# Performance work log

Hardware: AMD Instinct MI355X
Metric: run time of the kernel (lower is better)

The kernel has to match this reference:

```python
import math
import jax, jax.numpy as jnp
from jax import lax

D_MODEL = 2048
BATCH = 16
SEQ = 2048
DEPTH = 2

CHUNK = 64
Q_BLOCK = 128
NORM_EPS = 1e-6
D_FF = ((8 * D_MODEL // 3 + 127) // 128) * 128

RET_WIDTH = D_MODEL // 2
RET_HEADS = 4
RET_HEAD_DIM = RET_WIDTH // RET_HEADS
RET_THETA = 10000.0

SSM_WIDTH = D_MODEL - RET_WIDTH
SSM_GROUP = 16
SSM_GROUPS = SSM_WIDTH // SSM_GROUP
SSM_STATE = 64
DT_MIN = 1e-3
DT_MAX = 1e-1

DIFF_HEAD_DIM = 128
DIFF_HEADS = D_MODEL // (2 * DIFF_HEAD_DIM)
ROPE_THETA = 500000.0
ROPE_FRAC = 4

N_EVEN = (DEPTH + 1) // 2
N_ODD = DEPTH // 2


def rms_norm(x, g):
    xf = x.astype(jnp.float32)
    y = xf * lax.rsqrt(jnp.mean(xf * xf, axis=-1, keepdims=True) + NORM_EPS)
    return (y * g.astype(jnp.float32)).astype(x.dtype)


def head_rms(x):
    xf = x.astype(jnp.float32)
    return (xf * lax.rsqrt(jnp.mean(xf * xf, axis=-1, keepdims=True) + NORM_EPS)).astype(x.dtype)


def swiglu(x, w_gate, w_up, w_down):
    return (jax.nn.silu(x @ w_gate) * (x @ w_up)) @ w_down


def rope_tables(seq, rot_dim, theta):
    inv = 1.0 / (theta ** (jnp.arange(0, rot_dim, 2, dtype=jnp.float32) / rot_dim))
    ang = jnp.arange(seq, dtype=jnp.float32)[:, None] * inv[None, :]
    return jnp.cos(ang), jnp.sin(ang)


def apply_rotary(x, cos, sin):
    half = cos.shape[-1]
    c = cos[:, None, :].astype(x.dtype)
    s = sin[:, None, :].astype(x.dtype)
    x1 = x[..., :half]
    x2 = x[..., half:2 * half]
    return jnp.concatenate([x1 * c - x2 * s, x2 * c + x1 * s, x[..., 2 * half:]], axis=-1)


def retention(q, k, v):
    b, s, h, d = q.shape
    nc = s // CHUNK
    dt = q.dtype
    log_g = jnp.log(1.0 - 2.0 ** (-5.0 - jnp.arange(h, dtype=jnp.float32)))
    idx = jnp.arange(CHUNK, dtype=jnp.float32)
    intra_decay = jnp.exp(log_g[:, None, None] * jnp.abs(idx[:, None] - idx[None, :])).astype(dt)
    q_decay = jnp.exp(log_g[None, :] * (idx[:, None] + 1.0)).astype(dt)[None, :, :, None]
    k_decay = jnp.exp(log_g[None, :] * (CHUNK - 1.0 - idx[:, None])).astype(dt)[None, :, :, None]
    chunk_decay = jnp.exp(log_g * CHUNK).astype(dt)[None, :, None, None]
    k = k * (d ** -0.5)
    qc = q.reshape(b, nc, CHUNK, h, d)
    kc = k.reshape(b, nc, CHUNK, h, d)
    vc = v.reshape(b, nc, CHUNK, h, d)
    scores = jnp.einsum('bnihd,bnjhd->bnhij', qc, kc) * intra_decay
    intra = jnp.einsum('bnhij,bnjhd->bnihd', scores, vc)

    def step(state, xs):
        q_i, k_i, v_i = xs
        inter = jnp.einsum('bihd,bhde->bihe', q_i * q_decay, state)
        state = state * chunk_decay + jnp.einsum('bjhd,bjhe->bhde', k_i * k_decay, v_i)
        return state, inter

    xs = (jnp.moveaxis(qc, 1, 0), jnp.moveaxis(kc, 1, 0), jnp.moveaxis(vc, 1, 0))
    _, inter = lax.scan(step, jnp.zeros((b, h, d, d), dt), xs)
    out = intra + jnp.moveaxis(inter, 0, 1)
    return out.reshape(b, s, h, d)


def s5_block(u, lam_re, lam_im, log_step, b_re, b_im, c_re, c_im, d_skip, w_glu, b_glu):
    bsz, s, _ = u.shape
    dt = u.dtype
    ug = u.reshape(bsz, s, SSM_GROUPS, SSM_GROUP)
    f32 = jnp.float32
    step = jnp.exp(log_step.astype(f32))[:, None]
    lr = lam_re.astype(f32)
    li = lam_im.astype(f32)
    mag = jnp.exp(lr * step)
    a_re = mag * jnp.cos(li * step)
    a_im = mag * jnp.sin(li * step)
    den = lr * lr + li * li
    nr = a_re - 1.0
    f_re = (nr * lr + a_im * li) / den
    f_im = (a_im * lr - nr * li) / den
    br = b_re.astype(f32)
    bi = b_im.astype(f32)
    bb_re = (f_re[..., None] * br - f_im[..., None] * bi).astype(dt)
    bb_im = (f_re[..., None] * bi + f_im[..., None] * br).astype(dt)
    x_re = jnp.einsum('bsgp,gnp->bsgn', ug, bb_re)
    x_im = jnp.einsum('bsgp,gnp->bsgn', ug, bb_im)
    shape = (1, s, SSM_GROUPS, SSM_STATE)
    a_re_s = jnp.broadcast_to(a_re.astype(dt)[None, None], shape)
    a_im_s = jnp.broadcast_to(a_im.astype(dt)[None, None], shape)

    def combine(left, right):
        ar1, ai1, br1, bi1 = left
        ar2, ai2, br2, bi2 = right
        return (ar1 * ar2 - ai1 * ai2,
                ar1 * ai2 + ai1 * ar2,
                ar2 * br1 - ai2 * bi1 + br2,
                ar2 * bi1 + ai2 * br1 + bi2)

    _, _, h_re, h_im = lax.associative_scan(combine, (a_re_s, a_im_s, x_re, x_im), axis=1)
    y = (jnp.einsum('bsgn,gpn->bsgp', h_re, c_re) - jnp.einsum('bsgn,gpn->bsgp', h_im, c_im))
    y = y.reshape(bsz, s, SSM_WIDTH) + d_skip * u
    z = jax.nn.gelu(y)
    return z * jax.nn.sigmoid(z @ w_glu + b_glu)


def retention_s5_mixer(h, w_in, w_out, lam_re, lam_im, log_step, b_re, b_im, c_re, c_im,
                       d_skip, w_glu, b_glu, ret_cos, ret_sin):
    b, s, _ = h.shape
    proj = h @ w_in
    q, k, v, g, u = jnp.split(proj, [RET_WIDTH, 2 * RET_WIDTH, 3 * RET_WIDTH, 4 * RET_WIDTH], axis=-1)
    q = apply_rotary(q.reshape(b, s, RET_HEADS, RET_HEAD_DIM), ret_cos, ret_sin)
    k = apply_rotary(k.reshape(b, s, RET_HEADS, RET_HEAD_DIM), ret_cos, ret_sin)
    v = v.reshape(b, s, RET_HEADS, RET_HEAD_DIM)
    y_a = head_rms(retention(q, k, v)).reshape(b, s, RET_WIDTH) * jax.nn.silu(g)
    y_b = s5_block(u, lam_re, lam_im, log_step, b_re, b_im, c_re, c_im, d_skip, w_glu, b_glu)
    return jnp.concatenate([y_a, y_b], axis=-1) @ w_out


def diff_attention(h, w_qkv, w_out, lq1, lk1, lq2, lk2, subln, cos, sin, lambda_init):
    b, s, _ = h.shape
    q, k, v = jnp.split(h @ w_qkv, 3, axis=-1)
    q = apply_rotary(q.reshape(b, s, 2 * DIFF_HEADS, DIFF_HEAD_DIM), cos, sin)
    k = apply_rotary(k.reshape(b, s, 2 * DIFF_HEADS, DIFF_HEAD_DIM), cos, sin)
    q = q.reshape(b, s, DIFF_HEADS, 2, DIFF_HEAD_DIM)
    k = k.reshape(b, s, DIFF_HEADS, 2, DIFF_HEAD_DIM)
    v = v.reshape(b, s, DIFF_HEADS, 2 * DIFF_HEAD_DIM)
    f32 = jnp.float32
    lam = (jnp.exp(jnp.sum(lq1.astype(f32) * lk1.astype(f32)))
           - jnp.exp(jnp.sum(lq2.astype(f32) * lk2.astype(f32))) + lambda_init)
    scale = DIFF_HEAD_DIM ** -0.5
    neg = jnp.finfo(f32).min
    outs = []
    for blk in range(s // Q_BLOCK):
        q0 = blk * Q_BLOCK
        kv_end = q0 + Q_BLOCK
        qb = q[:, q0:kv_end]
        kb = k[:, :kv_end]
        vb = v[:, :kv_end]
        sc = jnp.einsum('bqhcd,bkhcd->bhcqk', qb, kb).astype(f32) * scale
        q_chunk = jnp.arange(q0, kv_end) // CHUNK
        k_chunk = jnp.arange(kv_end) // CHUNK
        sc = jnp.where(q_chunk[:, None] >= k_chunk[None, :], sc, neg)
        p = jax.nn.softmax(sc, axis=-1)
        attn = p[:, :, 0] - lam * p[:, :, 1]
        outs.append(jnp.einsum('bhqk,bkhe->bqhe', attn.astype(v.dtype), vb))
    o = jnp.concatenate(outs, axis=1)
    o = rms_norm(o, subln) * (1.0 - lambda_init)
    return o.reshape(b, s, D_MODEL) @ w_out


def setup_inputs(seed: int = 0) -> dict:
    key = jax.random.key(seed)
    ks = jax.random.split(key, 32)
    f32 = jnp.float32
    D = D_MODEL

    def nrm(k, shape, scale):
        return jax.random.normal(k, shape, f32) * scale

    n_idx = jnp.arange(SSM_STATE, dtype=f32)
    return {
        "x": jax.random.normal(ks[0], (BATCH, SEQ, D), f32),
        "ffn_norm": 1.0 + nrm(ks[1], (DEPTH, 2, D), 0.01),
        "ffn_w_gate": nrm(ks[2], (DEPTH, 2, D, D_FF), D ** -0.5),
        "ffn_w_up": nrm(ks[3], (DEPTH, 2, D, D_FF), D ** -0.5),
        "ffn_w_down": nrm(ks[4], (DEPTH, 2, D_FF, D), D_FF ** -0.5),
        "mix_norm": 1.0 + nrm(ks[5], (DEPTH, D), 0.01),
        "ab_w_in": nrm(ks[6], (N_EVEN, D, 4 * RET_WIDTH + SSM_WIDTH), D ** -0.5),
        "ab_w_out": nrm(ks[7], (N_EVEN, RET_WIDTH + SSM_WIDTH, D), (RET_WIDTH + SSM_WIDTH) ** -0.5),
        "ssm_lambda_re": -0.5 + nrm(ks[8], (N_EVEN, SSM_GROUPS, SSM_STATE), 0.01),
        "ssm_lambda_im": math.pi * n_idx + nrm(ks[9], (N_EVEN, SSM_GROUPS, SSM_STATE), 0.01),
        "ssm_log_step": jax.random.uniform(ks[10], (N_EVEN, SSM_GROUPS), f32,
                                           math.log(DT_MIN), math.log(DT_MAX)),
        "ssm_b_re": nrm(ks[11], (N_EVEN, SSM_GROUPS, SSM_STATE, SSM_GROUP), (2 * SSM_GROUP) ** -0.5),
        "ssm_b_im": nrm(ks[12], (N_EVEN, SSM_GROUPS, SSM_STATE, SSM_GROUP), (2 * SSM_GROUP) ** -0.5),
        "ssm_c_re": nrm(ks[13], (N_EVEN, SSM_GROUPS, SSM_GROUP, SSM_STATE), SSM_STATE ** -0.5),
        "ssm_c_im": nrm(ks[14], (N_EVEN, SSM_GROUPS, SSM_GROUP, SSM_STATE), SSM_STATE ** -0.5),
        "ssm_d": nrm(ks[15], (N_EVEN, SSM_WIDTH), 1.0),
        "ssm_w_glu": nrm(ks[16], (N_EVEN, SSM_WIDTH, SSM_WIDTH), SSM_WIDTH ** -0.5),
        "ssm_b_glu": nrm(ks[17], (N_EVEN, SSM_WIDTH), 0.01),
        "c_w_qkv": nrm(ks[18], (N_ODD, D, 3 * D), D ** -0.5),
        "c_w_out": nrm(ks[19], (N_ODD, D, D), D ** -0.5),
        "c_lambda_q1": nrm(ks[20], (N_ODD, DIFF_HEAD_DIM), 0.1),
        "c_lambda_k1": nrm(ks[21], (N_ODD, DIFF_HEAD_DIM), 0.1),
        "c_lambda_q2": nrm(ks[22], (N_ODD, DIFF_HEAD_DIM), 0.1),
        "c_lambda_k2": nrm(ks[23], (N_ODD, DIFF_HEAD_DIM), 0.1),
        "c_subln": 1.0 + nrm(ks[24], (N_ODD, 2 * DIFF_HEAD_DIM), 0.01),
        "final_norm": 1.0 + nrm(ks[25], (D,), 0.01),
    }


def reference(x, ffn_norm, ffn_w_gate, ffn_w_up, ffn_w_down, mix_norm, ab_w_in, ab_w_out,
              ssm_lambda_re, ssm_lambda_im, ssm_log_step, ssm_b_re, ssm_b_im, ssm_c_re, ssm_c_im,
# ... rest of the reference not shown
```

## Files before the change

kernel.hip:

```cpp
#include <hip/hip_runtime.h>
#include <hip/hip_cooperative_groups.h>
#include <cstdio>
#include <cstdint>
namespace cg = cooperative_groups;

#define LAS __attribute__((address_space(3)))
typedef unsigned short bf16_t;
typedef unsigned long long u64_t;
constexpr float SSQ_FIX = 16777216.0f, SSQ_INV = 1.0f / 16777216.0f;
typedef short bf16x8 __attribute__((ext_vector_type(8)));
typedef short s16x4 __attribute__((ext_vector_type(4)));
typedef float f32x4 __attribute__((ext_vector_type(4)));
typedef float f32x2 __attribute__((ext_vector_type(2)));
typedef float f32x16 __attribute__((ext_vector_type(16)));
typedef unsigned u32x4 __attribute__((ext_vector_type(4)));
typedef unsigned u32x2 __attribute__((ext_vector_type(2)));

#ifndef MK_PER_PHASE
#define MK_PER_PHASE 0
#endif

constexpr int TT = 32768, SEQ = 2048, DM = 2048, DFF = 5504, NGU = 2 * DFF;
constexpr int PW = 5120, QW = 6144;
constexpr float EPS = 1e-6f;
// ... 320 lines not shown
#pragma unroll
                for (int m = 0; m < 4; ++m) zz[ai][m] = *(const u32x4*)(Z + (size_t)(row0 + ai * 128 + m * 16) * 1024 + col0 + bj * 128);
#pragma unroll
            for (int ai = 0; ai < 2; ++ai)
#pragma unroll
                for (int m = 0; m < 4; ++m) {
                    const int row = row0 + ai * 128 + m * 16;
                    const u32x4 z4 = zz[ai][m];
                    const f32x4 v0 = acc[ai][bj][m][0] + bv0, v1 = acc[ai][bj][m][1] + bv1;
                    u32x4 w;
                    w.x = cvt_pk_bf16(bflo(z4.x) * fast_sigmoid(v0[0]), bfhi(z4.x) * fast_sigmoid(v0[1]));
                    w.y = cvt_pk_bf16(bflo(z4.y) * fast_sigmoid(v0[2]), bfhi(z4.y) * fast_sigmoid(v0[3]));
                    w.z = cvt_pk_bf16(bflo(z4.z) * fast_sigmoid(v1[0]), bfhi(z4.z) * fast_sigmoid(v1[1]));
                    w.w = cvt_pk_bf16(bflo(z4.w) * fast_sigmoid(v1[2]), bfhi(z4.w) * fast_sigmoid(v1[3]));
                    *(u32x4*)(Y + (size_t)row * DM + 1024 + col0 + bj * 128) = w;
                }
        }
    }
};

template <class Epi>
__device__ __forceinline__ void run_gemm(LAS unsigned char* lds, const bf16_t* A, const bf16_t* Bt, int M, int N, int K, const Epi E, int wgm = 8) {
    pg8::Gemm g{A, Bt, M, N, K}; pg8::StaticOrder S; S.init(M, N, (int)gridDim.x, (int)blockIdx.x, wgm);
    pg8::gemm_phase<Epi, pg8::StaticOrder, true, true>(lds, g, S, E);
}

__device__ __forceinline__ void conv_matrix(const float* __restrict__ W, bf16_t* __restrict__ WT, int K, int N, int mode, const float* __restrict__ gain, LAS float* scr, int gw, int NGW, int lane) {
    const int nblk = N / 64, nitems = (K / 64) * nblk;
    for (int item = gw; item < nitems; item += NGW) {
        const int kb = item / nblk, nb = item % nblk, k0 = 64 * kb, n0 = 64 * nb;
        const float gv = gain ? gain[k0 + lane] : 1.0f;
        const float* wp = W + (size_t)k0 * N + n0 + lane;
#pragma unroll
        for (int i = 0; i < 64; ++i) { const float v = wp[(size_t)i * N];
            scr[i * 65 + lane] = v * __builtin_bit_cast(float, __builtin_amdgcn_readlane(__builtin_bit_cast(int, gv), i)); }
        asm volatile("s_waitcnt lgkmcnt(0)" ::: "memory");
        const int c = lane & 7, ns = lane >> 3;
        const int rbase = (mode == 0) ? n0 : ((n0 >> 7) * 256 + (n0 & 127) + (mode == 2 ? 128 : 0));
#pragma unroll
        for (int j = 0; j < 8; ++j) { const int n = ns + 8 * j; const LAS float* sp = scr + (8 * c) * 65 + n;
            u32x4 o; o.x = pk2(sp[0 * 65], sp[1 * 65]); o.y = pk2(sp[2 * 65], sp[3 * 65]); o.z = pk2(sp[4 * 65], sp[5 * 65]); o.w = pk2(sp[6 * 65], sp[7 * 65]);
            *(u32x4*)(WT + (size_t)(rbase + n) * K + k0 + 8 * c) = o; }
        asm volatile("s_waitcnt lgkmcnt(0)" ::: "memory");
    }
}

template <bool TO_BF16>
__device__ __forceinline__ void rmsnorm_phase(const float* in, const float* __restrict__ g, bf16_t* outb, float* outf, int gw, int NGW, int lane) {
    f32x4 gv[8];
#pragma unroll
    for (int j = 0; j < 8; ++j) gv[j] = ((const f32x4*)g)[lane + 64 * j];
    for (int row = gw; row < TT; row += NGW) {
        const f32x4* xr = (const f32x4*)(in + (size_t)row * DM) + lane;
        f32x4 v[8]; float ss = 0.f;
#pragma unroll
        for (int j = 0; j < 8; ++j) { v[j] = xr[64 * j]; ss += (v[j][0] * v[j][0] + v[j][1] * v[j][1]) + (v[j][2] * v[j][2] + v[j][3] * v[j][3]); }
        const float rs = 1.0f / sqrtf(wave_sum(ss) * (1.0f / DM) + EPS);
#pragma unroll
        for (int j = 0; j < 8; ++j) {
            const f32x4 y = v[j] * rs * gv[j];
            if constexpr (TO_BF16) { u32x2 w; w.x = pk2(y[0], y[1]); w.y = pk2(y[2], y[3]); *((u32x2*)(outb + (size_t)row * DM) + lane + 64 * j) = w; }
            else { *((f32x4*)(outf + (size_t)row * DM) + lane + 64 * j) = y; }
        }
    }
}

__device__ __forceinline__ void cast_phase(const float* in, bf16_t* outb, u64_t* ssq, int gw, int NGW, int lane) {
    for (int row = gw; row < TT; row += NGW) {
// ... 29 lines not shown

__device__ __forceinline__ void tables_phase(unsigned char* ws, const float* const* in_unused, const float* lam_re, const float* lam_im, const float* log_step, const float* b_re, const float* b_im,
                                             const float* lq1, const float* lk1, const float* lq2, const float* lk2, int gtid, int NT_) {
    float* rcos = (float*)(ws + WS_RCOS); float* rsin = (float*)(ws + WS_RSIN); float* acos_ = (float*)(ws + WS_ACOS); float* asin_ = (float*)(ws + WS_ASIN);
    float* s5a = (float*)(ws + WS_S5A); float* s5bb = (float*)(ws + WS_S5BB);
    for (int i = gtid; i < SEQ * 128; i += NT_) {
        const int pos = i >> 7, f = i & 127;
        const float inv = (float)exp2(-((double)(2 * f) / 256.0) * 13.287712379549449);
        const float ang = (float)pos * inv; double s, c; sincos_d((double)ang, s, c); rcos[i] = (float)c; rsin[i] = (float)s;
    }
    for (int i = gtid; i < SEQ * 16; i += NT_) {
        const int pos = i >> 4, f = i & 15;
        const float inv = (float)exp2(-((double)(2 * f) / 32.0) * 18.931568569324174);
        const float ang = (float)pos * inv; double s, c; sincos_d((double)ang, s, c); acos_[i] = (float)c; asin_[i] = (float)s;
    }
    for (int i = gtid; i < 64 * 64; i += NT_) {
        const int g = i >> 6;
        const double step = exp((double)log_step[g]), lr = (double)lam_re[i], li = (double)lam_im[i];
        const double mag = exp(lr * step); double s, c; sincos_d(li * step, s, c);
        const double are = mag * c, aim = mag * s, den = lr * lr + li * li, nr = are - 1.0;
        const double fre = (nr * lr + aim * li) / den, fim = (aim * lr - nr * li) / den;
        s5a[2 * i] = (float)are; s5a[2 * i + 1] = (float)aim;
        for (int p = 0; p < 16; ++p) { const double br = (double)b_re[i * 16 + p], bi = (double)b_im[i * 16 + p];
            s5bb[(size_t)i * 32 + p] = (float)(fre * br - fim * bi); s5bb[(size_t)i * 32 + 16 + p] = (float)(fre * bi + fim * br); }
    }
    if (gtid == 0) { float s1 = 0.f, s2 = 0.f; for (int i = 0; i < 128; ++i) { s1 += lq1[i] * lk1[i]; s2 += lq2[i] * lk2[i]; }
        ((float*)(ws + WS_CTL))[0] = expf(s1) - expf(s2) + LAMBDA_INIT; }
}

__device__ __forceinline__ void s5_phase(LAS unsigned char* lds, const unsigned char* ws, const bf16_t* proj, const float* c_re, const float* c_im, const float* dskip, bf16_t* z,
                                         int vcu, int G, int wave, int lane) {
    const float* s5a = (const float*)(ws + WS_S5A); const float* s5bb = (const float*)(ws + WS_S5BB);
    LAS bf16_t* Hc = (LAS bf16_t*)(lds + wave * 8704);
    const int fr = lane & 15, fq = lane >> 4;
    for (int seq = vcu * 8 + wave; seq < 1024; seq += G * 8) {
        const int b = seq >> 6, g = seq & 63, n = lane;
        float bbre[16], bbim[16];
#pragma unroll
        for (int p = 0; p < 16; ++p) { bbre[p] = s5bb[(size_t)(g * 64 + n) * 32 + p]; bbim[p] = s5bb[(size_t)(g * 64 + n) * 32 + 16 + p]; }
        const float are = s5a[2 * (g * 64 + n)], aim = s5a[2 * (g * 64 + n) + 1];
        bf16x8 cf[4];
#pragma unroll
        for (int ks = 0; ks < 4; ++ks) { u32x4 w; unsigned* wp = (unsigned*)&w;
#pragma unroll
            for (int j2 = 0; j2 < 4; ++j2) { float v[2];
#pragma unroll
                for (int e = 0; e < 2; ++e) { const int k = 32 * ks + 8 * fq + 2 * j2 + e; v[e] = (k < 64) ? c_re[(size_t)(g * 16 + fr) * 64 + k] : -c_im[(size_t)(g * 16 + fr) * 64 + (k - 64)]; }
                wp[j2] = pk2(v[0], v[1]); }
            cf[ks] = __builtin_bit_cast(bf16x8, w); }
        const float dsk = dskip[g * 16 + fr];
        float hre = 0.f, him = 0.f;
        for (int ch = 0; ch < SEQ / 32; ++ch) {
            const size_t row0 = (size_t)b * SEQ + ch * 32;
            const bf16_t* up = proj + (row0 + (lane & 31)) * PW + 4096 + g * 16;
            const u32x4 ua = *(const u32x4*)up, ub = *(const u32x4*)(up + 8);
            float uf[16];
            uf[0] = bflo(ua.x); uf[1] = bfhi(ua.x); uf[2] = bflo(ua.y); uf[3] = bfhi(ua.y); uf[4] = bflo(ua.z); uf[5] = bfhi(ua.z); uf[6] = bflo(ua.w); uf[7] = bfhi(ua.w);
            uf[8] = bflo(ub.x); uf[9] = bfhi(ub.x); uf[10] = bflo(ub.y); uf[11] = bfhi(ub.y); uf[12] = bflo(ub.z); uf[13] = bfhi(ub.z); uf[14] = bflo(ub.w); uf[15] = bfhi(ub.w);
#pragma unroll
            for (int k = 0; k < 32; ++k) {
                f32x2 xx = (f32x2){0.f, 0.f};
#pragma unroll
                for (int p = 0; p < 16; ++p) { const float su = __builtin_bit_cast(float, __builtin_amdgcn_readlane(__builtin_bit_cast(int, uf[p]), k));
                    xx = __builtin_elementwise_fma((f32x2){su, su}, (f32x2){bbre[p], bbim[p]}, xx); }
                const float nr = are * hre - aim * him + xx[0], ni = are * him + aim * hre + xx[1]; hre = nr; him = ni;
                Hc[k * 136 + n] = (bf16_t)f2bf(hre); Hc[k * 136 + 64 + n] = (bf16_t)f2bf(him);
            }
#pragma unroll
            for (int sb = 0; sb < 2; ++sb) {
                f32x4 y = (f32x4){0.f, 0.f, 0.f, 0.f};
#pragma unroll
                for (int ks = 0; ks < 4; ++ks) { const bf16x8 hf = *(const LAS bf16x8*)(Hc + (16 * sb + fr) * 136 + 32 * ks + 8 * fq); y = __builtin_amdgcn_mfma_f32_16x16x32_bf16(hf, cf[ks], y, 0, 0, 0); }
#pragma unroll
                for (int i = 0; i < 4; ++i) { const size_t row = row0 + 16 * sb + 4 * fq + i;
                    const float uu = bf2f(proj[row * PW + 4096 + g * 16 + fr]); const float yy = y[i] + dsk * uu;
                    z[row * 1024 + g * 16 + fr] = (bf16_t)f2bf(gelu_tanh_f(yy)); }
            }
        }
    }
}

#define MF32(a, b, c) __builtin_amdgcn_mfma_f32_32x32x16_bf16((a), (b), (c), 0, 0, 0)
#define AT_WAITV(n) asm volatile("s_waitcnt vmcnt(" #n ")" ::: "memory")
#define AT_BAR() asm volatile("s_waitcnt lgkmcnt(0)\n\ts_barrier" ::: "memory")
__device__ __forceinline__ s16x4 vtr(const LAS unsigned char* p) { typedef short v4i16_t __attribute__((ext_vector_type(4))); return __builtin_bit_cast(s16x4, __builtin_amdgcn_ds_read_tr16_b64_v4i16((LAS v4i16_t*)p)); }
__device__ __forceinline__ int crow(int i, int h) { return (i & 3) + 8 * (i >> 2) + 4 * h; }

template <int MODE>
__device__ __forceinline__ void attn_unit(LAS unsigned char* lds, const bf16_t* src, const int pitch, const int kcol, const int vcol, const int b, const int h, const int ub,
                                          bf16_t* outp, const bf16_t* gsrc, const float* subln, const float lam) {
    constexpr int NKS = MODE ? 8 : 16, NDB = 4, ROWS = MODE ? 64 : 128;
    const int tid = threadIdx.x, lane = tid & 63, r = lane & 31, hh = lane >> 5;
    const int wid = __builtin_amdgcn_readfirstlane(tid >> 6);
    const int rg = MODE ? (wid & 1) : (wid & 3), vh = MODE ? ((wid >> 1) & 1) : (wid >> 2), cc = MODE ? (wid >> 2) : 0;
    const size_t rowbase = (size_t)b * SEQ; const int q0 = ub * ROWS, NT = MODE ? (ub + 1) : (2 * ub + 2);
    const int qrow = q0 + rg * 32 + r;
    AT_WAITV(0);
#define AT_ISSUE(t, buf) do { const bf16_t* gk_ = src + (rowbase + (size_t)(t) * 64) * pitch; int rv_ = r; asm volatile("" : "+v"(rv_)); \
        _Pragma("unroll") for (int i_ = 0; i_ < 4; ++i_) { const int c_ = wid * 4 + i_; const int row_ = c_ * 2 + hh; \
            const unsigned ok_ = (unsigned)(row_ * pitch + kcol + ((rv_ ^ (row_ & 15)) << 3)); \
            __builtin_amdgcn_global_load_lds((const unsigned*)(gk_ + ok_), (LAS unsigned*)(lds + (buf) * 65536 + c_ * 1024), 16, 0, 0); \
            const unsigned ov_ = (unsigned)(row_ * pitch + vcol + ((rv_ ^ ((row_ & 3) << 2)) << 3)); \
            __builtin_amdgcn_global_load_lds((const unsigned*)(gk_ + ov_), (LAS unsigned*)(lds + (buf) * 65536 + 32768 + c_ * 1024), 16, 0, 0); } } while (0)
    AT_ISSUE(0, 0);
    bf16x8 qf[NKS];
    { const bf16_t* qp = src + (rowbase + qrow) * pitch + h * 256 + cc * 128 + 8 * hh;
#pragma unroll
      for (int d0 = 0; d0 < NKS; ++d0) qf[d0] = *(const bf16x8*)(qp + 16 * d0); }
    f32x16 O[NDB];
#pragma unroll
// ... 102 lines not shown
#pragma unroll
                for (int i = 0; i < 16; ++i) { const float o = O[db][i] * inv - lam * X[(db * 16 + i) * 64 + lane]; O[db][i] = o; ss += o * o; }
        }
        ss += __shfl_xor(ss, 32);
        if (hh == 0) SS[wid * 32 + r] = ss;
        AT_BAR();
        if (cc == 0) {
            ss += SS[(wid ^ 2) * 32 + r];
            const float rs = (1.0f - LAMBDA_INIT) / sqrtf(ss * (1.0f / 256.0f) + EPS);
            bf16_t* op = outp + orow * DM + h * 256 + vh * 128 + 4 * hh;
            const float* slp = subln + vh * 128 + 4 * hh;
#pragma unroll
            for (int db = 0; db < NDB; ++db)
#pragma unroll
                for (int i4 = 0; i4 < 4; ++i4) { const int d = 32 * db + 8 * i4;
                    const f32x4 sl = *(const f32x4*)(slp + d);
                    u32x2 w; w.x = cvt_pk_bf16(O[db][4 * i4] * rs * sl[0], O[db][4 * i4 + 1] * rs * sl[1]); w.y = cvt_pk_bf16(O[db][4 * i4 + 2] * rs * sl[2], O[db][4 * i4 + 3] * rs * sl[3]);
                    *(u32x2*)(op + d) = w; }
        }
        AT_BAR();
    } else {
        float ss = 0.f;
#pragma unroll
        for (int db = 0; db < NDB; ++db)
#pragma unroll
            for (int i = 0; i < 16; ++i) ss += O[db][i] * O[db][i];
        ss += __shfl_xor(ss, 32);
        if (hh == 0) SS[wid * 32 + r] = ss;
        AT_BAR();
        ss += SS[(wid ^ 4) * 32 + r];
        const float rs = 1.0f / sqrtf(ss * (1.0f / 256.0f) + EPS);
        const bf16_t* gp = gsrc + orow * PW + 3072 + h * 256 + vh * 128 + 4 * hh;
        bf16_t* op = outp + orow * DM + h * 256 + vh * 128 + 4 * hh;
#pragma unroll
        for (int db = 0; db < NDB; ++db)
#pragma unroll
            for (int i4 = 0; i4 < 4; ++i4) { const int d = 32 * db + 8 * i4;
                const u32x2 gg = *(const u32x2*)(gp + d);
                u32x2 w; w.x = cvt_pk_bf16(O[db][4 * i4] * rs * silu_f(bflo(gg.x)), O[db][4 * i4 + 1] * rs * silu_f(bfhi(gg.x)));
                w.y = cvt_pk_bf16(O[db][4 * i4 + 2] * rs * silu_f(bflo(gg.y)), O[db][4 * i4 + 3] * rs * silu_f(bfhi(gg.y)));
                *(u32x2*)(op + d) = w; }
        AT_BAR();
    }
#undef AT_ISSUE
}

__device__ __forceinline__ void attn_unit_diff128(LAS unsigned char* lds, const bf16_t* src, const int pitch, const int kcol, const int vcol, const int b, const int h, const int ub,
                                                  bf16_t* outp, const float* subln, const float lam) {
    constexpr int NKS = 8, NDB = 8;
    const int tid = threadIdx.x, lane = tid & 63, r = lane & 31, hh = lane >> 5;
    const int wid = __builtin_amdgcn_readfirstlane(tid >> 6);
    const int rg = wid & 3, cc = wid >> 2;
    const size_t rowbase = (size_t)b * SEQ; const int q0 = ub * 128, NT = 2 * ub + 2;
    const int qrow = q0 + rg * 32 + r;
    AT_WAITV(0);
#define AT_ISSUE(t, buf) do { const bf16_t* gk_ = src + (rowbase + (size_t)(t) * 64) * pitch; int rv_ = r; asm volatile("" : "+v"(rv_)); \
        _Pragma("unroll") for (int i_ = 0; i_ < 4; ++i_) { const int c_ = wid * 4 + i_; const int row_ = c_ * 2 + hh; \
            const unsigned ok_ = (unsigned)(row_ * pitch + kcol + ((rv_ ^ (row_ & 15)) << 3)); \
            __builtin_amdgcn_global_load_lds((const unsigned*)(gk_ + ok_), (LAS unsigned*)(lds + (buf) * 65536 + c_ * 1024), 16, 0, 0); \
            const unsigned ov_ = (unsigned)(row_ * pitch + vcol + ((rv_ ^ ((row_ & 3) << 2)) << 3)); \
            __builtin_amdgcn_global_load_lds((const unsigned*)(gk_ + ov_), (LAS unsigned*)(lds + (buf) * 65536 + 32768 + c_ * 1024), 16, 0, 0); } } while (0)
    AT_ISSUE(0, 0);
    bf16x8 qf[NKS];
    { const bf16_t* qp = src + (rowbase + qrow) * pitch + h * 256 + cc * 128 + 8 * hh;
#pragma unroll
      for (int d0 = 0; d0 < NKS; ++d0) qf[d0] = *(const bf16x8*)(qp + 16 * d0); }
    f32x16 O[NDB];
#pragma unroll
    for (int db = 0; db < NDB; ++db)
#pragma unroll
        for (int i = 0; i < 16; ++i) O[db][i] = 0.f;
// ... 45 lines not shown
                    const LAS unsigned char* vp = vb + (((4 * db) ^ q4v) << 4);
#pragma unroll
                    for (int ks = 0; ks < 2; ++ks) {
                        const int kvb = 32 * blk + 16 * ks;
                        const s16x4 lo = vtr(vp + kvb * 512), hi = vtr(vp + (kvb + 8) * 512);
                        const bf16x8 vf = __builtin_shufflevector(lo, hi, 0, 1, 2, 3, 4, 5, 6, 7);
                        O[db] = MF32(vf, pf[ks], O[db]);
                    }
                    if (db & 1) __builtin_amdgcn_sched_barrier(0);
                }
            }
        }
        AT_BAR();
    }
    const size_t orow = rowbase + qrow;
    const float l = lrun + __shfl_xor(lrun, 32); const float inv = 1.0f / l;
    LAS float* X = (LAS float*)(lds + rg * 32768);
    if (cc == 1) {
#pragma unroll
        for (int db = 0; db < NDB; ++db)
#pragma unroll
            for (int i = 0; i < 16; ++i) X[(db * 16 + i) * 64 + lane] = O[db][i] * inv;
    }
    AT_BAR();
    if (cc == 0) {
        float ss = 0.f;
#pragma unroll
        for (int db = 0; db < NDB; ++db)
#pragma unroll
            for (int i = 0; i < 16; ++i) { const float o = O[db][i] * inv - lam * X[(db * 16 + i) * 64 + lane]; O[db][i] = o; ss += o * o; }
        ss += __shfl_xor(ss, 32);
        const float rs = (1.0f - LAMBDA_INIT) / sqrtf(ss * (1.0f / 256.0f) + EPS);
        bf16_t* op = outp + orow * DM + h * 256 + 4 * hh;
        const float* slp = subln + 4 * hh;
#pragma unroll
        for (int db = 0; db < NDB; ++db)
#pragma unroll
            for (int i4 = 0; i4 < 4; ++i4) { const int d = 32 * db + 8 * i4;
                const f32x4 sl = *(const f32x4*)(slp + d);
                u32x2 w; w.x = cvt_pk_bf16(O[db][4 * i4] * rs * sl[0], O[db][4 * i4 + 1] * rs * sl[1]); w.y = cvt_pk_bf16(O[db][4 * i4 + 2] * rs * sl[2], O[db][4 * i4 + 3] * rs * sl[3]);
                *(u32x2*)(op + d) = w; }
    }
    AT_BAR();
#undef AT_ISSUE
}

template <int MODE>
__device__ __forceinline__ void attn_phase(LAS unsigned char* lds, const bf16_t* src, int pitch, int kcol0, int vcol0, int nheads, bf16_t* outp, const bf16_t* gsrc, const float* subln, float lam, int vcu, int G) {
    constexpr int NU = 16;
    const int npairs = 16 * nheads * (NU / 2);
    for (int pr = vcu; pr < npairs; pr += G) {
        const int bh = pr / (NU / 2), p = pr % (NU / 2), b = bh / nheads, h = bh % nheads;
        if constexpr (MODE) {
            attn_unit_diff128(lds, src, pitch, kcol0 + h * 256, vcol0 + h * 256, b, h, NU - 1 - p, outp, subln, lam);
            attn_unit_diff128(lds, src, pitch, kcol0 + h * 256, vcol0 + h * 256, b, h, p, outp, subln, lam);
        } else {
            attn_unit<0>(lds, src, pitch, kcol0 + h * 256, vcol0 + h * 256, b, h, NU - 1 - p, outp, gsrc, subln, lam);
            attn_unit<0>(lds, src, pitch, kcol0 + h * 256, vcol0 + h * 256, b, h, p, outp, gsrc, subln, lam);
        }
    }
}

#define XB_TMO      128
#define XB_XCNT(j)  (256  + 64 * (j))
#define XB_XSUB(j)  (1280 + 64 * (j))
#define XB_XGEN(j)  (2304 + 64 * (j))
#define XB_TOP      3328
#define XB_TOPGEN   3392
#define XCD_BAR_WORDS 3456
#define XB_SPIN_CAP (1u << 18)
__device__ __forceinline__ unsigned xb_ld(unsigned* p)              { return __hip_atomic_load(p, __ATOMIC_RELAXED, __HIP_MEMORY_SCOPE_AGENT); }
__device__ __forceinline__ unsigned xb_add(unsigned* p, unsigned v) { return __hip_atomic_fetch_add(p, v, __ATOMIC_RELAXED, __HIP_MEMORY_SCOPE_AGENT); }
__device__ __forceinline__ unsigned xb_xcc_id() { return (unsigned)__builtin_amdgcn_s_getreg((3 << 11) | 20) & 0xFu; }
#define XB_SPIN(cond, bar) do { unsigned _sp = 0; while (cond) { __builtin_amdgcn_s_sleep(1); \
    if ((++_sp & 255u) == 0u) { if (xb_ld(&(bar)[XB_TMO])) break; if (_sp > XB_SPIN_CAP) { atomicAdd(&(bar)[XB_TMO], 1u); break; } } } } while (0)
struct XcdBarrier { unsigned* bar; unsigned x; volatile LAS unsigned* st; };
__device__ __forceinline__ XcdBarrier xcd_barrier_post(unsigned* bar, volatile LAS unsigned* st) {
    XcdBarrier b; b.bar = bar; b.x = xb_xcc_id(); b.st = st;
    if (threadIdx.x == 0) (void)xb_add(&bar[XB_XCNT(b.x)], 1u);
    return b;
}
__device__ __forceinline__ void xcd_barrier_complete(unsigned* bar, unsigned x, unsigned& nloc, unsigned& nx) {
    const unsigned G = gridDim.x * gridDim.y * gridDim.z;
// ... 75 lines not shown
    bf16_t* YC = (bf16_t*)(ws + WS_YC);
    const float* rcos = (const float*)(ws + WS_RCOS); const float* rsin = (const float*)(ws + WS_RSIN);
    const float* acos_ = (const float*)(ws + WS_ACOS); const float* asin_ = (const float*)(ws + WS_ASIN);
    if (IN(0)) REP(0) {
        LAS float* scr = (LAS float*)(lds + wave * 16640);
        const size_t gsz = (size_t)DM * DFF;
#pragma unroll 1
        for (int i = 0; i < 4; ++i) {
            conv_matrix(P.in[2] + i * gsz, Wgu + (size_t)i * NGU * DM, DM, DFF, 1, ffn_norm + i * DM, scr, gw, NGW, lane);
            conv_matrix(P.in[3] + i * gsz, Wgu + (size_t)i * NGU * DM, DM, DFF, 2, ffn_norm + i * DM, scr, gw, NGW, lane);
            conv_matrix(P.in[4] + i * gsz, Wd + (size_t)i * DM * DFF, DFF, DM, 0, nullptr, scr, gw, NGW, lane);
        }
        conv_matrix(P.in[6], Win, DM, PW, 0, mix_norm, scr, gw, NGW, lane);
        conv_matrix(P.in[7], Wout, DM, DM, 0, nullptr, scr, gw, NGW, lane);
        conv_matrix(P.in[16], Wglu, 1024, 1024, 0, nullptr, scr, gw, NGW, lane);
        conv_matrix(P.in[18], Wqkv, DM, QW, 0, mix_norm + DM, scr, gw, NGW, lane);
        conv_matrix(P.in[19], Wco, DM, DM, 0, nullptr, scr, gw, NGW, lane);
        tables_phase(ws, nullptr, P.in[8], P.in[9], P.in[10], P.in[11], P.in[12], P.in[20], P.in[21], P.in[22], P.in[23], vcu * 512 + tid, G * 512);
        for (int i = vcu * 512 + tid; i < 6 * TT; i += G * 512) SSQ[TT + i] = 0ull;
        cast_phase(x, XN, SSQ, gw, NGW, lane);
    }
    SYNC(0);
#if !MK_PER_PHASE
    if ((DUPMASK >> 20) & 1u) { for (int q_ = 0; q_ < 32; ++q_) grid.sync(); }
#endif
    if (IN(1)) { run_gemm(lds, XN, Wgu, TT, NGU, DM, EpiSwiglu{BIG, DFF, SSQ}); if ((DUPMASK >> 1) & 1u) { run_gemm(lds, XN, Wgu, TT, NGU, DM, EpiSwiglu{BIG, DFF, SSQ}); } }
    SYNC(1);
    if (IN(2)) run_gemm(lds, BIG, Wd, TT, DM, DFF, EpiResid<true, false, 1>{x, nullptr, XN, SSQ + 1 * TT}, WGM_DOWN);
    if (IN(2) && ((DUPMASK >> 2) & 1u)) run_gemm(lds, BIG, Wd, TT, DM, DFF, EpiResid<false, false, 2>{nullptr, nullptr, XN, nullptr});
    SYNC(2);
    if (IN(3)) { run_gemm(lds, XN, Win, TT, PW, DM, EpiWin{BIG, rcos, rsin, SSQ + 1 * TT}); if ((DUPMASK >> 3) & 1u) { run_gemm(lds, XN, Win, TT, PW, DM, EpiWin{BIG, rcos, rsin, SSQ + 1 * TT}); } }
    SYNC(3);
    if (IN(4)) REP(4) {
        const int GH = G / 2;
        const bool do_ret = !(rep_ == 1 && ((DUPMASK >> 22) & 1u)), do_s5 = !(rep_ == 1 && ((DUPMASK >> 21) & 1u));
        if (G >= 2 && vcu < GH) { if (do_ret) attn_phase<0>(lds, BIG, PW, 1024, 2048, 4, YC, BIG, nullptr, 0.f, vcu, GH); }
        else if (G >= 2) { if (do_s5) s5_phase(lds, ws, BIG, P.in[13], P.in[14], P.in[15], ZB, vcu - GH, G - GH, wave, lane); }
        else { attn_phase<0>(lds, BIG, PW, 1024, 2048, 4, YC, BIG, nullptr, 0.f, vcu, G); s5_phase(lds, ws, BIG, P.in[13], P.in[14], P.in[15], ZB, vcu, G, wave, lane); }
    }
    SYNC(4);
    if (IN(5)) run_gemm(lds, ZB, Wglu, TT, 1024, 1024, EpiGlu{ZB, P.in[17], YC});
    SYNC(5);
    if (IN(6)) run_gemm(lds, YC, Wout, TT, DM, DM, EpiResid<false, false, 0>{nullptr, nullptr, XN, SSQ + 2 * TT});
    if (IN(6) && ((DUPMASK >> 6) & 1u)) run_gemm(lds, YC, Wout, TT, DM, DM, EpiResid<false, false, 2>{nullptr, nullptr, XN, nullptr});
    SYNC(6);
    if (IN(7)) { run_gemm(lds, XN, Wgu + (size_t)1 * NGU * DM, TT, NGU, DM, EpiSwiglu{BIG, DFF, SSQ + 2 * TT}); if ((DUPMASK >> 7) & 1u) { run_gemm(lds, XN, Wgu + (size_t)1 * NGU * DM, TT, NGU, DM, EpiSwiglu{BIG, DFF, SSQ + 2 * TT}); } }
    SYNC(7);
    if (IN(8)) run_gemm(lds, BIG, Wd + (size_t)1 * DM * DFF, TT, DM, DFF, EpiResid<false, false, 1>{nullptr, nullptr, XN, SSQ + 3 * TT}, WGM_DOWN);
    if (IN(8) && ((DUPMASK >> 8) & 1u)) run_gemm(lds, BIG, Wd + (size_t)1 * DM * DFF, TT, DM, DFF, EpiResid<false, false, 2>{nullptr, nullptr, XN, nullptr});
    SYNC(8);
    if (IN(9)) { run_gemm(lds, XN, Wgu + (size_t)2 * NGU * DM, TT, NGU, DM, EpiSwiglu{BIG, DFF, SSQ + 3 * TT}); if ((DUPMASK >> 9) & 1u) { run_gemm(lds, XN, Wgu + (size_t)2 * NGU * DM, TT, NGU, DM, EpiSwiglu{BIG, DFF, SSQ + 3 * TT}); } }
    SYNC(9);
    if (IN(10)) run_gemm(lds, BIG, Wd + (size_t)2 * DM * DFF, TT, DM, DFF, EpiResid<false, false, 1>{nullptr, nullptr, XN, SSQ + 4 * TT}, WGM_DOWN);
    if (IN(10) && ((DUPMASK >> 10) & 1u)) run_gemm(lds, BIG, Wd + (size_t)2 * DM * DFF, TT, DM, DFF, EpiResid<false, false, 2>{nullptr, nullptr, XN, nullptr});
    SYNC(10);
    if (IN(11)) { run_gemm(lds, XN, Wqkv, TT, QW, DM, EpiQkv{BIG, acos_, asin_, SSQ + 4 * TT}); if ((DUPMASK >> 11) & 1u) { run_gemm(lds, XN, Wqkv, TT, QW, DM, EpiQkv{BIG, acos_, asin_, SSQ + 4 * TT}); } }
    SYNC(11);
#ifndef NO_A1
    if (IN(12)) REP(12) { const float lam = ((const float*)(ws + WS_CTL))[0]; attn_phase<1>(lds, BIG, QW, 2048, 4096, 8, YC, nullptr, P.in[24], lam, vcu, G); }
#endif
    SYNC(12);
    if (IN(13)) run_gemm(lds, YC, Wco, TT, DM, DM, EpiResid<false, false, 0>{nullptr, nullptr, XN, SSQ + 5 * TT});
    if (IN(13) && ((DUPMASK >> 13) & 1u)) run_gemm(lds, YC, Wco, TT, DM, DM, EpiResid<false, false, 2>{nullptr, nullptr, XN, nullptr});
    SYNC(13);
    if (IN(14)) { run_gemm(lds, XN, Wgu + (size_t)3 * NGU * DM, TT, NGU, DM, EpiSwiglu{BIG, DFF, SSQ + 5 * TT}); if ((DUPMASK >> 14) & 1u) { run_gemm(lds, XN, Wgu + (size_t)3 * NGU * DM, TT, NGU, DM, EpiSwiglu{BIG, DFF, SSQ + 5 * TT}); } }
    SYNC(14);
    if (IN(15)) run_gemm(lds, BIG, Wd + (size_t)3 * DM * DFF, TT, DM, DFF, EpiResid<false, false, 1>{nullptr, nullptr, XN, SSQ + 6 * TT}, WGM_DOWN);
    if (IN(15) && ((DUPMASK >> 15) & 1u)) run_gemm(lds, BIG, Wd + (size_t)3 * DM * DFF, TT, DM, DFF, EpiResid<false, false, 2>{nullptr, nullptr, XN, nullptr});
    SYNC(15);
    if (IN(16)) final_phase(XN, SSQ + 6 * TT, P.in[25], out, gw, NGW, lane);
#undef IN
// ... 30 lines not shown
```

Measured before the change: 10.62 ms.

## Rebalance retention/S5 phase work split and prefetch S5 inputs via LDS

Replaces the half/half CU split between retention attention and the S5 scan with an explicit per-CU assignment: when the grid has 256 CUs, half the CUs take a hand-picked bitmask of retention query blocks, and the other half run S5 first and then one or two retention blocks each. Other grid sizes fall back to a linear walk over units. The S5 scan now prefetches the next chunk's inputs into registers, stages the u values in LDS instead of using readlane, and splits the FMA chain across two accumulators. Smaller tweaks batch the weight-conversion loads, hoist the gate loads in the retention epilogue, and cache the subln weights in LDS. The hard-coded masks assume 256 CUs and fixed unit costs, and the extra LDS regions add pressure on shared memory.

```diff
diff --git a/kernel.hip b/kernel.hip
--- a/kernel.hip
+++ b/kernel.hip
@@ -376,8 +376,14 @@
         const float gv = gain ? gain[k0 + lane] : 1.0f;
         const float* wp = W + (size_t)k0 * N + n0 + lane;
 #pragma unroll
-        for (int i = 0; i < 64; ++i) { const float v = wp[(size_t)i * N];
-            scr[i * 65 + lane] = v * __builtin_bit_cast(float, __builtin_amdgcn_readlane(__builtin_bit_cast(int, gv), i)); }
+        for (int hb = 0; hb < 2; ++hb) {
+            float v[32];
+#pragma unroll
+            for (int i = 0; i < 32; ++i) v[i] = wp[(size_t)(32 * hb + i) * N];
+            asm volatile("" ::: "memory");
+#pragma unroll
+            for (int i = 0; i < 32; ++i) scr[(32 * hb + i) * 65 + lane] = v[i] * __builtin_bit_cast(float, __builtin_amdgcn_readlane(__builtin_bit_cast(int, gv), 32 * hb + i));
+        }
         asm volatile("s_waitcnt lgkmcnt(0)" ::: "memory");
         const int c = lane & 7, ns = lane >> 3;
         const int rbase = (mode == 0) ? n0 : ((n0 >> 7) * 256 + (n0 & 127) + (mode == 2 ? 128 : 0));
@@ -473,6 +479,7 @@
                                          int vcu, int G, int wave, int lane) {
     const float* s5a = (const float*)(ws + WS_S5A); const float* s5bb = (const float*)(ws + WS_S5BB);
     LAS bf16_t* Hc = (LAS bf16_t*)(lds + wave * 8704);
+    LAS float* Uc = (LAS float*)(lds + 8 * 8704 + wave * 2048);
     const int fr = lane & 15, fq = lane >> 4;
     for (int seq = vcu * 8 + wave; seq < 1024; seq += G * 8) {
         const int b = seq >> 6, g = seq & 63, n = lane;
@@ -491,19 +498,38 @@
             cf[ks] = __builtin_bit_cast(bf16x8, w); }
         const float dsk = dskip[g * 16 + fr];
         float hre = 0.f, him = 0.f;
+        const bf16_t* ubase = proj + (size_t)b * SEQ * PW + 4096 + g * 16;
+        u32x4 ua = *(const u32x4*)(ubase + (size_t)(lane & 31) * PW), ub = *(const u32x4*)(ubase + (size_t)(lane & 31) * PW + 8);
+        unsigned short uu[2][4];
+#pragma unroll
+        for (int sb = 0; sb < 2; ++sb)
+#pragma unroll
+            for (int i = 0; i < 4; ++i) uu[sb][i] = ubase[(size_t)(16 * sb + 4 * fq + i) * PW + fr];
         for (int ch = 0; ch < SEQ / 32; ++ch) {
             const size_t row0 = (size_t)b * SEQ + ch * 32;
-            const bf16_t* up = proj + (row0 + (lane & 31)) * PW + 4096 + g * 16;
-            const u32x4 ua = *(const u32x4*)up, ub = *(const u32x4*)(up + 8);
-            float uf[16];
-            uf[0] = bflo(ua.x); uf[1] = bfhi(ua.x); uf[2] = bflo(ua.y); uf[3] = bfhi(ua.y); uf[4] = bflo(ua.z); uf[5] = bfhi(ua.z); uf[6] = bflo(ua.w); uf[7] = bfhi(ua.w);
-            uf[8] = bflo(ub.x); uf[9] = bfhi(ub.x); uf[10] = bflo(ub.y); uf[11] = bfhi(ub.y); uf[12] = bflo(ub.z); uf[13] = bfhi(ub.z); uf[14] = bflo(ub.w); uf[15] = bfhi(ub.w);
+            const int chn = (ch + 1 < SEQ / 32) ? ch + 1 : ch;
+            const bf16_t* unext = ubase + (size_t)chn * 32 * PW;
+            const u32x4 ua_n = *(const u32x4*)(unext + (size_t)(lane & 31) * PW), ub_n = *(const u32x4*)(unext + (size_t)(lane & 31) * PW + 8);
+            unsigned short uu_n[2][4];
+#pragma unroll
+            for (int sb = 0; sb < 2; ++sb)
+#pragma unroll
+                for (int i = 0; i < 4; ++i) uu_n[sb][i] = unext[(size_t)(16 * sb + 4 * fq + i) * PW + fr];
+            if (lane < 32) {
+                LAS f32x4* up4 = (LAS f32x4*)(Uc + lane * 16);
+                up4[0] = (f32x4){bflo(ua.x), bfhi(ua.x), bflo(ua.y), bfhi(ua.y)}; up4[1] = (f32x4){bflo(ua.z), bfhi(ua.z), bflo(ua.w), bfhi(ua.w)};
+                up4[2] = (f32x4){bflo(ub.x), bfhi(ub.x), bflo(ub.y), bfhi(ub.y)}; up4[3] = (f32x4){bflo(ub.z), bfhi(ub.z), bflo(ub.w), bfhi(ub.w)};
+            }
 #pragma unroll
             for (int k = 0; k < 32; ++k) {
-                f32x2 xx = (f32x2){0.f, 0.f};
-#pragma unroll
-                for (int p = 0; p < 16; ++p) { const float su = __builtin_bit_cast(float, __builtin_amdgcn_readlane(__builtin_bit_cast(int, uf[p]), k));
-                    xx = __builtin_elementwise_fma((f32x2){su, su}, (f32x2){bbre[p], bbim[p]}, xx); }
+                f32x2 xa = (f32x2){0.f, 0.f}, xb = (f32x2){0.f, 0.f};
+#pragma unroll
+                for (int q = 0; q < 4; ++q) { const f32x4 u4 = *(const LAS f32x4*)(Uc + k * 16 + 4 * q);
+                    xa = __builtin_elementwise_fma((f32x2){u4[0], u4[0]}, (f32x2){bbre[4 * q], bbim[4 * q]}, xa);
+                    xb = __builtin_elementwise_fma((f32x2){u4[1], u4[1]}, (f32x2){bbre[4 * q + 1], bbim[4 * q + 1]}, xb);
+                    xa = __builtin_elementwise_fma((f32x2){u4[2], u4[2]}, (f32x2){bbre[4 * q + 2], bbim[4 * q + 2]}, xa);
+                    xb = __builtin_elementwise_fma((f32x2){u4[3], u4[3]}, (f32x2){bbre[4 * q + 3], bbim[4 * q + 3]}, xb); }
+                const f32x2 xx = xa + xb;
                 const float nr = are * hre - aim * him + xx[0], ni = are * him + aim * hre + xx[1]; hre = nr; him = ni;
                 Hc[k * 136 + n] = (bf16_t)f2bf(hre); Hc[k * 136 + 64 + n] = (bf16_t)f2bf(him);
             }
@@ -514,9 +540,14 @@
                 for (int ks = 0; ks < 4; ++ks) { const bf16x8 hf = *(const LAS bf16x8*)(Hc + (16 * sb + fr) * 136 + 32 * ks + 8 * fq); y = __builtin_amdgcn_mfma_f32_16x16x32_bf16(hf, cf[ks], y, 0, 0, 0); }
 #pragma unroll
                 for (int i = 0; i < 4; ++i) { const size_t row = row0 + 16 * sb + 4 * fq + i;
-                    const float uu = bf2f(proj[row * PW + 4096 + g * 16 + fr]); const float yy = y[i] + dsk * uu;
+                    const float yy = y[i] + dsk * bf2f(uu[sb][i]);
                     z[row * 1024 + g * 16 + fr] = (bf16_t)f2bf(gelu_tanh_f(yy)); }
             }
+            ua = ua_n; ub = ub_n;
+#pragma unroll
+            for (int sb = 0; sb < 2; ++sb)
+#pragma unroll
+                for (int i = 0; i < 4; ++i) uu[sb][i] = uu_n[sb][i];
         }
     }
 }
@@ -685,11 +716,16 @@
         const float rs = 1.0f / sqrtf(ss * (1.0f / 256.0f) + EPS);
         const bf16_t* gp = gsrc + orow * PW + 3072 + h * 256 + vh * 128 + 4 * hh;
         bf16_t* op = outp + orow * DM + h * 256 + vh * 128 + 4 * hh;
+        u32x2 ggv[NDB][4];
 #pragma unroll
         for (int db = 0; db < NDB; ++db)
 #pragma unroll
+            for (int i4 = 0; i4 < 4; ++i4) ggv[db][i4] = *(const u32x2*)(gp + 32 * db + 8 * i4);
+#pragma unroll
+        for (int db = 0; db < NDB; ++db)
+#pragma unroll
             for (int i4 = 0; i4 < 4; ++i4) { const int d = 32 * db + 8 * i4;
-                const u32x2 gg = *(const u32x2*)(gp + d);
+                const u32x2 gg = ggv[db][i4];
                 u32x2 w; w.x = cvt_pk_bf16(O[db][4 * i4] * rs * silu_f(bflo(gg.x)), O[db][4 * i4 + 1] * rs * silu_f(bfhi(gg.x)));
                 w.y = cvt_pk_bf16(O[db][4 * i4 + 2] * rs * silu_f(bflo(gg.y)), O[db][4 * i4 + 3] * rs * silu_f(bfhi(gg.y)));
                 *(u32x2*)(op + d) = w; }
@@ -801,12 +837,12 @@
         ss += __shfl_xor(ss, 32);
         const float rs = (1.0f - LAMBDA_INIT) / sqrtf(ss * (1.0f / 256.0f) + EPS);
         bf16_t* op = outp + orow * DM + h * 256 + 4 * hh;
-        const float* slp = subln + 4 * hh;
+        const LAS float* slp = (const LAS float*)(lds + 132096) + 4 * hh;
 #pragma unroll
         for (int db = 0; db < NDB; ++db)
 #pragma unroll
             for (int i4 = 0; i4 < 4; ++i4) { const int d = 32 * db + 8 * i4;
-                const f32x4 sl = *(const f32x4*)(slp + d);
+                const f32x4 sl = *(const LAS f32x4*)(slp + d);
                 u32x2 w; w.x = cvt_pk_bf16(O[db][4 * i4] * rs * sl[0], O[db][4 * i4 + 1] * rs * sl[1]); w.y = cvt_pk_bf16(O[db][4 * i4 + 2] * rs * sl[2], O[db][4 * i4 + 3] * rs * sl[3]);
                 *(u32x2*)(op + d) = w; }
     }
@@ -818,6 +854,7 @@
 __device__ __forceinline__ void attn_phase(LAS unsigned char* lds, const bf16_t* src, int pitch, int kcol0, int vcol0, int nheads, bf16_t* outp, const bf16_t* gsrc, const float* subln, float lam, int vcu, int G) {
     constexpr int NU = 16;
     const int npairs = 16 * nheads * (NU / 2);
+    if constexpr (MODE) { if (threadIdx.x < 256) ((LAS float*)(lds + 132096))[threadIdx.x] = subln[threadIdx.x]; __syncthreads(); }
     for (int pr = vcu; pr < npairs; pr += G) {
         const int bh = pr / (NU / 2), p = pr % (NU / 2), b = bh / nheads, h = bh % nheads;
         if constexpr (MODE) {
@@ -959,11 +996,21 @@
     if (IN(3)) { run_gemm(lds, XN, Win, TT, PW, DM, EpiWin{BIG, rcos, rsin, SSQ + 1 * TT}); if ((DUPMASK >> 3) & 1u) { run_gemm(lds, XN, Win, TT, PW, DM, EpiWin{BIG, rcos, rsin, SSQ + 1 * TT}); } }
     SYNC(3);
     if (IN(4)) REP(4) {
-        const int GH = G / 2;
         const bool do_ret = !(rep_ == 1 && ((DUPMASK >> 22) & 1u)), do_s5 = !(rep_ == 1 && ((DUPMASK >> 21) & 1u));
-        if (G >= 2 && vcu < GH) { if (do_ret) attn_phase<0>(lds, BIG, PW, 1024, 2048, 4, YC, BIG, nullptr, 0.f, vcu, GH); }
-        else if (G >= 2) { if (do_s5) s5_phase(lds, ws, BIG, P.in[13], P.in[14], P.in[15], ZB, vcu - GH, G - GH, wave, lane); }
-        else { attn_phase<0>(lds, BIG, PW, 1024, 2048, 4, YC, BIG, nullptr, 0.f, vcu, G); s5_phase(lds, ws, BIG, P.in[13], P.in[14], P.in[15], ZB, vcu, G, wave, lane); }
+        unsigned mask = 0u; int bh = 0, lin = -1, s5i = vcu, s5g = G; bool s5 = true;
+        if (G == 256) {
+            if (vcu < 128) { bh = vcu >> 1; mask = (vcu & 1) ? 0x03FDu : 0xE402u; s5 = false; }
+            else { const int j = vcu - 128; bh = j >> 1; mask = 1u << (11 + (j & 1)); s5i = j; s5g = 128; }
+        } else lin = vcu;
+        if (s5 && do_s5) s5_phase(lds, ws, BIG, P.in[13], P.in[14], P.in[15], ZB, s5i, s5g, wave, lane);
+        __syncthreads();
+        if (do_ret) for (;;) {
+            int ub;
+            if (lin < 0) { if (!mask) break; ub = 31 - __clz((int)mask); mask &= ~(1u << ub); }
+            else { if (lin >= 1024) break; bh = lin >> 4; ub = 15 - (lin & 15); lin += G; }
+            const int b = bh >> 2, h = bh & 3;
+            attn_unit<0>(lds, BIG, PW, 1024 + h * 256, 2048 + h * 256, b, h, ub, YC, BIG, nullptr, 0.f);
+        }
     }
     SYNC(4);
     if (IN(5)) run_gemm(lds, ZB, Wglu, TT, 1024, 1024, EpiGlu{ZB, P.in[17], YC});
```

New measurement: 10.53 ms. About the same (-0.9%).
